# Kernel tuning notes

Measured on AMD Instinct MI355X. Metric: run time of the kernel, lower is better.

The kernel has to match this reference:

```python
import math
import jax, jax.numpy as jnp
from jax import lax


D_MODEL = 1024
BATCH = 8
SEQ = 4096
DEPTH = 1
DEC_BATCH = 2
DEC_SEQ = 8192

HEAD_DIM = 64
N_ATTN_HEADS = 8
ATTN_WIDTH = N_ATTN_HEADS * HEAD_DIM
ROT_DIM = HEAD_DIM // 4
ROPE_THETA = 500000.0
DILATED_PATTERNS = ((128, 1), (512, 4), (2048, 16))
N_SSM_HEADS = 8
SSM_HEAD_DIM = 64
SSM_WIDTH = N_SSM_HEADS * SSM_HEAD_DIM
SSM_GROUPS = 2
D_STATE = 128
CONV_K = 5
CHUNK = 128
CONV_CH = SSM_WIDTH + 2 * SSM_GROUPS * D_STATE
MIX_WIDTH = ATTN_WIDTH + SSM_WIDTH
IN_SIZES = (ATTN_WIDTH, ATTN_WIDTH, ATTN_WIDTH, SSM_WIDTH, SSM_WIDTH,
            SSM_GROUPS * D_STATE, SSM_GROUPS * D_STATE, N_SSM_HEADS, N_SSM_HEADS)
IN_WIDTH = 3 * ATTN_WIDTH + 2 * SSM_WIDTH + 2 * SSM_GROUPS * D_STATE + 2 * N_SSM_HEADS
N_EXPERTS = 16
CAPACITY_FACTOR = 2
D_FF_EXPERT = 2816
ALPHA = (2.0 * DEPTH) ** 0.25
BETA = (8.0 * DEPTH) ** -0.25
LN_EPS = 1e-5
RMS_EPS = 1e-5


def layer_norm(x, g, b):
    xf = x.astype(jnp.float32)
    mu = jnp.mean(xf, axis=-1, keepdims=True)
    var = jnp.mean(jnp.square(xf - mu), axis=-1, keepdims=True)
    return ((xf - mu) * lax.rsqrt(var + LN_EPS) * g.astype(jnp.float32) + b.astype(jnp.float32)).astype(x.dtype)


def partial_rotary(t, pos):
    half = ROT_DIM // 2
    inv = ROPE_THETA ** (-jnp.arange(half, dtype=jnp.float32) * 2.0 / ROT_DIM)
    ang = pos.astype(jnp.float32)[:, None] * inv[None, :]
    cos = jnp.cos(ang)[None, :, None, :].astype(t.dtype)
    sin = jnp.sin(ang)[None, :, None, :].astype(t.dtype)
    t1 = t[..., :half]
    t2 = t[..., half:ROT_DIM]
    return jnp.concatenate([t1 * cos - t2 * sin, t2 * cos + t1 * sin, t[..., ROT_DIM:]], axis=-1)


def dilated_window_attention(q, k, v, window, dil):
    b, s, h, e = q.shape
    half = window // (2 * dil)
    L = s // dil
    nb = -(-L // half)
    Lp = nb * half

    def to_sub(t):
        t = t.reshape(b, L, dil, h, e).transpose(0, 2, 1, 3, 4)
        t = jnp.pad(t, ((0, 0), (0, 0), (0, Lp - L), (0, 0), (0, 0)))
        return t.reshape(b, dil, nb, half, h, e)

    def band(t):
        tp = jnp.pad(t, ((0, 0), (0, 0), (1, 1), (0, 0), (0, 0), (0, 0)))
        return jnp.concatenate([tp[:, :, :-2], tp[:, :, 1:-1], tp[:, :, 2:]], axis=3)

    qs = to_sub(q)
    kb = band(to_sub(k))
    vb = band(to_sub(v))
    qpos = jnp.arange(nb)[:, None] * half + jnp.arange(half)[None, :]
    kpos = (jnp.arange(nb)[:, None] - 1) * half + jnp.arange(3 * half)[None, :]
    mask = ((jnp.abs(qpos[:, :, None] - kpos[:, None, :]) <= half)
            & (kpos[:, None, :] >= 0) & (kpos[:, None, :] < L))
    scores = jnp.einsum('bdnqhe,bdnkhe->bdnhqk', qs, kb,
                        preferred_element_type=jnp.float32) * (e ** -0.5)
    scores = jnp.where(mask[None, None, :, None], scores, -jnp.inf)
    lse = jax.nn.logsumexp(scores, axis=-1)
    p = jnp.exp(scores - lse[..., None])
    o = jnp.einsum('bdnhqk,bdnkhe->bdnqhe', p, vb.astype(jnp.float32))
    o = o.reshape(b, dil, Lp, h, e)[:, :, :L].transpose(0, 2, 1, 3, 4).reshape(b, s, h, e)
    lse = lse.transpose(0, 1, 2, 4, 3).reshape(b, dil, Lp, h)[:, :, :L]
    lse = lse.transpose(0, 2, 1, 3).reshape(b, s, h)
    return o, lse


def centred_dwconv(u, w, bias):
    out = lax.conv_general_dilated(u, w[:, None, :].astype(u.dtype), window_strides=(1,),
                                   padding=[(CONV_K // 2, CONV_K // 2)],
                                   dimension_numbers=('NWC', 'WIO', 'NWC'),
                                   feature_group_count=u.shape[-1])
    return out + bias.astype(u.dtype)


def ssd_scan(x, dt, A, Bm, Cm):
    b, s, h, p = x.shape
    g = Bm.shape[2]
    r = h // g
    n = Bm.shape[3]
    nc = s // CHUNK
    xc = x.astype(jnp.float32).reshape(b, nc, CHUNK, g, r, p)
    dtc = dt.reshape(b, nc, CHUNK, g, r)
    Bc = Bm.astype(jnp.float32).reshape(b, nc, CHUNK, g, n)
    Cc = Cm.astype(jnp.float32).reshape(b, nc, CHUNK, g, n)
    a_cs = jnp.cumsum(dtc * A.reshape(g, r), axis=2)
    xdt = xc * dtc[..., None]
    diff = a_cs[:, :, :, None] - a_cs[:, :, None, :]
    tri = jnp.tril(jnp.ones((CHUNK, CHUNK), dtype=bool))[:, :, None, None]
    Lm = jnp.exp(jnp.where(tri, diff, -jnp.inf))
    cb = jnp.einsum('bclgn,bcsgn->bclsg', Cc, Bc)
    y_diag = jnp.einsum('bclsgr,bcsgrp->bclgrp', cb[..., None] * Lm, xdt)
    decay_to_end = jnp.exp(a_cs[:, :, -1:] - a_cs)
    states = jnp.einsum('bclgn,bclgr,bclgrp->bcgrpn', Bc, decay_to_end, xdt)
    chunk_decay = jnp.exp(a_cs[:, :, -1])

    def step(prev, inp):
        st, dec = inp
        return prev * dec[..., None, None] + st, prev

    init = jnp.zeros((b, g, r, p, n), jnp.float32)
    _, prev_states = lax.scan(step, init, (states.swapaxes(0, 1), chunk_decay.swapaxes(0, 1)))
    prev_states = prev_states.swapaxes(0, 1)
    y_off = jnp.einsum('bclgn,bcgrpn,bclgr->bclgrp', Cc, prev_states, jnp.exp(a_cs))
    return (y_diag + y_off).reshape(b, s, h, p)


def hybrid_mixer(x, w_in, conv_w, conv_b, dt_bias, a_log, d_skip, ssm_norm_w, w_out):
    b, s, _ = x.shape
    proj = x @ w_in
    cuts = []
    acc = 0
    for sz in IN_SIZES[:-1]:
        acc += sz
        cuts.append(acc)
    q, k, v, z, xs, Bs, Cs, dtf, dtb = jnp.split(proj, cuts, axis=-1)

    pos = jnp.arange(s)
    q = partial_rotary(q.reshape(b, s, N_ATTN_HEADS, HEAD_DIM), pos)
    k = partial_rotary(k.reshape(b, s, N_ATTN_HEADS, HEAD_DIM), pos)
    v = v.reshape(b, s, N_ATTN_HEADS, HEAD_DIM)
    outs = []
    lses = []
    for window, dil in DILATED_PATTERNS:
        o_i, l_i = dilated_window_attention(q, k, v, window, dil)
        outs.append(o_i)
        lses.append(l_i)
    wts = jax.nn.softmax(jnp.stack(lses, axis=0), axis=0)
    attn = jnp.sum(wts[..., None] * jnp.stack(outs, axis=0), axis=0)
    attn = attn.reshape(b, s, ATTN_WIDTH).astype(x.dtype)

    xBC = jax.nn.silu(centred_dwconv(jnp.concatenate([xs, Bs, Cs], axis=-1), conv_w, conv_b))
    xs, Bs, Cs = jnp.split(xBC, [SSM_WIDTH, SSM_WIDTH + SSM_GROUPS * D_STATE], axis=-1)
    xh = xs.reshape(b, s, N_SSM_HEADS, SSM_HEAD_DIM)
    Bg = Bs.reshape(b, s, SSM_GROUPS, D_STATE)
    Cg = Cs.reshape(b, s, SSM_GROUPS, D_STATE)
    dtb32 = dt_bias.astype(jnp.float32)
    dt_f = jax.nn.softplus(dtf.astype(jnp.float32) + dtb32[0])
    dt_b = jax.nn.softplus(dtb.astype(jnp.float32) + dtb32[1])
    A = -jnp.exp(a_log.astype(jnp.float32))
    rev = lambda t: jnp.flip(t, axis=1)
    y_f = ssd_scan(xh, dt_f, A[0], Bg, Cg)
    y_b = rev(ssd_scan(rev(xh), rev(dt_b), A[1], rev(Bg), rev(Cg)))
    y = y_f + y_b + d_skip.astype(jnp.float32)[:, None] * xh.astype(jnp.float32)
    y = y.reshape(b, s, SSM_WIDTH) * jax.nn.silu(z.astype(jnp.float32))
    y = y * lax.rsqrt(jnp.mean(jnp.square(y), axis=-1, keepdims=True) + RMS_EPS) * ssm_norm_w.astype(jnp.float32)

    return jnp.concatenate([attn, y.astype(x.dtype)], axis=-1) @ w_out


def expert_choice_ffn(x, w_router, w_gate, w_up, w_down):
    b, s, d = x.shape
    T = b * s
    cap = CAPACITY_FACTOR * T // N_EXPERTS
    h = x.reshape(T, d)
    aff = jax.nn.softmax((h @ w_router).astype(jnp.float32), axis=-1)
    gate_vals, tok_idx = lax.top_k(aff.T, cap)
    xg = h[tok_idx]
    hid = jax.nn.silu(jnp.einsum('ecd,edf->ecf', xg, w_gate)) * jnp.einsum('ecd,edf->ecf', xg, w_up)
    out = jnp.einsum('ecf,efd->ecd', hid, w_down) * gate_vals[..., None].astype(x.dtype)
    y = jnp.zeros_like(h).at[tok_idx.reshape(-1)].add(out.reshape(-1, d))
    return y.reshape(b, s, d)


def setup_inputs(seed: int = 0) -> dict:
    key = jax.random.key(seed)
    ks = jax.random.split(key, 20)
    f32 = jnp.float32
    x_prompt = jax.random.normal(ks[0], (BATCH, SEQ, D_MODEL), f32)
    x_sample = jax.random.normal(ks[1], (DEC_BATCH, DEC_SEQ, D_MODEL), f32)
    w_in = jax.random.normal(ks[2], (DEPTH, D_MODEL, IN_WIDTH), f32) * D_MODEL ** -0.5
    conv_w = jax.random.normal(ks[3], (DEPTH, CONV_K, CONV_CH), f32) * CONV_K ** -0.5
    conv_b = 0.02 * jax.random.normal(ks[4], (DEPTH, CONV_CH), f32)
    u = jax.random.uniform(ks[5], (DEPTH, 2, N_SSM_HEADS), f32)
    dt0 = jnp.exp(u * (math.log(0.1) - math.log(1e-3)) + math.log(1e-3))
    dt_bias = dt0 + jnp.log(-jnp.expm1(-dt0))
    a_log = jnp.log(jax.random.uniform(ks[6], (DEPTH, 2, N_SSM_HEADS), f32, minval=1.0, maxval=16.0))
    d_skip = 1.0 + 0.1 * jax.random.normal(ks[7], (DEPTH, N_SSM_HEADS), f32)
    ssm_norm_w = 1.0 + 0.1 * jax.random.normal(ks[8], (DEPTH, SSM_WIDTH), f32)
    w_out = jax.random.normal(ks[9], (DEPTH, MIX_WIDTH, D_MODEL), f32) * (MIX_WIDTH ** -0.5) * BETA
    ln1_g = 1.0 + 0.1 * jax.random.normal(ks[10], (DEPTH, D_MODEL), f32)
    ln1_b = 0.02 * jax.random.normal(ks[11], (DEPTH, D_MODEL), f32)
    w_router = jax.random.normal(ks[12], (DEPTH, D_MODEL, N_EXPERTS), f32) * D_MODEL ** -0.5
    w_gate = jax.random.normal(ks[13], (DEPTH, N_EXPERTS, D_MODEL, D_FF_EXPERT), f32) * D_MODEL ** -0.5
    w_up = jax.random.normal(ks[14], (DEPTH, N_EXPERTS, D_MODEL, D_FF_EXPERT), f32) * D_MODEL ** -0.5
    w_down = jax.random.normal(ks[15], (DEPTH, N_EXPERTS, D_FF_EXPERT, D_MODEL), f32) * (D_FF_EXPERT ** -0.5) * BETA
    ln2_g = 1.0 + 0.1 * jax.random.normal(ks[16], (DEPTH, D_MODEL), f32)
    ln2_b = 0.02 * jax.random.normal(ks[17], (DEPTH, D_MODEL), f32)
    return {'x_prompt': x_prompt, 'x_sample': x_sample, 'w_in': w_in, 'conv_w': conv_w,
            'conv_b': conv_b, 'dt_bias': dt_bias, 'a_log': a_log, 'd_skip': d_skip,
            'ssm_norm_w': ssm_norm_w, 'w_out': w_out, 'ln1_g': ln1_g, 'ln1_b': ln1_b,
            'w_router': w_router, 'w_gate': w_gate, 'w_up': w_up, 'w_down': w_down,
            'ln2_g': ln2_g, 'ln2_b': ln2_b}


def reference(x_prompt, x_sample, w_in, conv_w, conv_b, dt_bias, a_log, d_skip, ssm_norm_w,
              w_out, ln1_g, ln1_b, w_router, w_gate, w_up, w_down, ln2_g, ln2_b):
    def trunk(x):
        for l in range(DEPTH):
            mix = hybrid_mixer(x, w_in[l], conv_w[l], conv_b[l], dt_bias[l], a_log[l],
                               d_skip[l], ssm_norm_w[l], w_out[l])
            x = layer_norm(ALPHA * x + mix, ln1_g[l], ln1_b[l])
            ffn = expert_choice_ffn(x, w_router[l], w_gate[l], w_up[l], w_down[l])
            x = layer_norm(ALPHA * x + ffn, ln2_g[l], ln2_b[l])
        return x

    y_prompt = trunk(x_prompt)
    y_sample = trunk(x_sample)
    return (y_prompt, y_sample)
```

## Files before the change

### kernel.hip

```cpp
#include <hip/hip_runtime.h>
#include <hip/hip_cooperative_groups.h>
#include <cstdio>
#include <cstdint>
namespace cg = cooperative_groups;

#define DI __device__ __forceinline__
#define LAS __attribute__((address_space(3)))
typedef unsigned short bf16_t;
typedef short bf16x8 __attribute__((ext_vector_type(8)));
typedef short s16x4 __attribute__((ext_vector_type(4)));
typedef float f32x4 __attribute__((ext_vector_type(4)));
typedef unsigned u32x4 __attribute__((ext_vector_type(4)));
typedef unsigned u32x2 __attribute__((ext_vector_type(2)));
typedef int i32x4 __attribute__((ext_vector_type(4)));
typedef int i32x8 __attribute__((ext_vector_type(8)));

constexpr int TT = 49152;
constexpr int TP = 32768;
constexpr int DM = 1024;
constexpr int INW = 3088;
constexpr int FF = 2816;
constexpr int NE = 16;
constexpr int SLOTS_E = 6144;
constexpr float ALPHA = 1.189207115002721f;
constexpr float LN_EPS = 1e-5f, RMS_EPS = 1e-5f;

constexpr size_t MiB = 1u << 20;
constexpr size_t TILE_ELEMS = (size_t)TT * 256;
constexpr size_t TILE_BYTES = TILE_ELEMS * 2;
constexpr size_t WS_WI = 0;
constexpr size_t WS_WO = 6 * MiB;
constexpr size_t WS_DT = 8 * MiB;
constexpr size_t WS_ROPE = 11 * MiB;
constexpr size_t WS_AFF = 12 * MiB;
constexpr size_t WS_IDX = 15 * MiB;
constexpr size_t WS_GATE = 15 * MiB + 512 * 1024;
constexpr size_t WS_P = 20 * MiB;
constexpr size_t WS_XC = 308 * MiB;
constexpr size_t WS_XB = 404 * MiB;
constexpr size_t WS_MIX = WS_XB;
constexpr size_t WS_YF = WS_P + 8 * TILE_BYTES;
constexpr size_t WS_YB = WS_P + 10 * TILE_BYTES;
constexpr size_t WS_INV = 16 * MiB;
constexpr size_t WS_WD = 20 * MiB;
constexpr size_t WS_WGU = 108 * MiB;
constexpr size_t WS_EO = 212 * MiB;
constexpr size_t WS_X1B = 308 * MiB;
constexpr size_t WS_HID = 404 * MiB;
constexpr size_t WS_END = 668 * MiB;

constexpr int LDS_BYTES = 147456;
constexpr int NTHR = 512;

DI unsigned f2bf(float f) { unsigned u = __float_as_uint(f); return (u + 0x7fffu + ((u >> 16) & 1u)) >> 16; }
DI unsigned pk2(float lo, float hi) { return f2bf(lo) | (f2bf(hi) << 16); }
DI unsigned pk4_f8(float a, float b, float c, float d) { int w = 0; w = __builtin_amdgcn_cvt_pk_fp8_f32(a, b, w, false); w = __builtin_amdgcn_cvt_pk_fp8_f32(c, d, w, true); return (unsigned)w; }
DI i32x8 cat8(bf16x8 lo, bf16x8 hi) { const i32x4 a = __builtin_bit_cast(i32x4, lo), b = __builtin_bit_cast(i32x4, hi); return __builtin_shufflevector(a, b, 0, 1, 2, 3, 4, 5, 6, 7); }
constexpr float WGU_SCALE = 32.0f, WD_SCALE = 64.0f;
DI float bflo(unsigned u) { return __uint_as_float(u << 16); }
DI float bfhi(unsigned u) { return __uint_as_float(u & 0xffff0000u); }
DI float wave_sum(float v) {
#pragma unroll
    for (int o = 1; o < 64; o <<= 1) v += __shfl_xor(v, o);
    return v;
}
DI void st_tr8_pair(LAS bf16_t* base, int stride, int colpair, int lane, const u32x4 v) {
    const unsigned px = __shfl_xor(v.x, 1), py = __shfl_xor(v.y, 1), pz = __shfl_xor(v.z, 1), pw = __shfl_xor(v.w, 1);
    const bool odd = (lane & 1) != 0;
    const unsigned d0 = odd ? ((px >> 16) | (v.x & 0xffff0000u)) : ((v.x & 0xffffu) | (px << 16));
    const unsigned d1 = odd ? ((py >> 16) | (v.y & 0xffff0000u)) : ((v.y & 0xffffu) | (py << 16));
    const unsigned d2 = odd ? ((pz >> 16) | (v.z & 0xffff0000u)) : ((v.z & 0xffffu) | (pz << 16));
    const unsigned d3 = odd ? ((pw >> 16) | (v.w & 0xffff0000u)) : ((v.w & 0xffffu) | (pw << 16));
    LAS unsigned* wp = (LAS unsigned*)(base + (odd ? stride : 0)) + colpair;
    wp[0] = d0; wp[stride] = d1; wp[2 * stride] = d2; wp[3 * stride] = d3;
}
DI float silu_f(float x) { return x / (1.0f + __expf(-x)); }
#define LDS_WAIT() asm volatile("s_waitcnt lgkmcnt(0)" ::: "memory")

struct Params { const float* in[18]; float* out; unsigned char* ws; };
DI int lane_id() { int l = (int)__builtin_amdgcn_mbcnt_hi(~0u, __builtin_amdgcn_mbcnt_lo(~0u, 0u)); asm volatile("" : "+v"(l)); return l; }
#define TIDX(wave_) ((wave_) * 64 + lane_id())

DI const float* xrow_ptr(const Params& p, int t) { return t < TP ? p.in[0] + (size_t)t * DM : p.in[1] + (size_t)(t - TP) * DM; }

namespace pg8 {
constexpr int BM = 256, BK = 64, HALF = 128, HTB = HALF * BK * 2, NXCD = 8, WGM = 8;
DI int lds_byte(int r, int c) { const int st = (r >> 4) * 2 + (c >> 5), rr = r & 15, cc = c & 31, ob = rr * 64 + cc * 2; return st * 1024 + (ob ^ (((ob >> 9) & 1) << 5)); }
DI void stage_rc(int b, int& R, int& C) { const int st = b / 1024, sb = b % 1024, swz = sb ^ (((sb >> 9) & 1) << 5); R = (st >> 1) * 16 + swz / 64; C = (st & 1) * 32 + (swz % 64) / 2; }
DI int perm32(int rho) { const int n = rho >> 4, i = rho & 15; return 8 * (i >> 2) + 4 * n + (i & 3); }

struct Unit { int pm, pn, bt; };

DI int xcd_remap(int L, int nwg) { const int q = nwg / NXCD, r = nwg % NXCD, xcd = L % NXCD, off = L / NXCD; return (xcd < r ? xcd * (q + 1) : r * (q + 1) + (xcd - r) * q) + off; }

struct SchedPlain {
    int nM, nN, nwg, G, c;
    DI void init(int M, int N, int G_, int c_) { nM = M / BM; nN = N / BM; nwg = nM * nN; G = G_; c = c_; }
    DI bool next(int i, Unit& u) const {
        const int L = i * G + c; if (L >= nwg) return false;
        const int wgid = xcd_remap(L, nwg);
        const int nig = WGM * nN, gid = wgid / nig, fm = gid * WGM, gsz = (nM - fm) < WGM ? (nM - fm) : WGM;
        u.pm = fm + ((wgid % nig) % gsz); u.pn = (wgid % nig) / gsz; u.bt = u.pn; return true;
    }
    DI int arow(const Unit& u, int r) const { return u.pm * BM + r; }
};
template <int NPN, bool GATHER> struct SchedGrouped {
    int G, c; const int* idx;
    DI bool next(int i, Unit& u) const {
        constexpr int PER_E = 24 * NPN, NWG = NE * PER_E;
        const int L = i * G + c; if (L >= NWG) return false;
        const int wgid = xcd_remap(L, NWG);
        const int e = wgid / PER_E, rem = wgid % PER_E;
        const int gid = rem / (8 * NPN), w2 = rem % (8 * NPN);
        u.pm = e * 24 + gid * 8 + (w2 % 8); u.pn = w2 / 8; u.bt = e * NPN + u.pn; return true;
    }
    DI int arow(const Unit& u, int r) const { if (GATHER) return idx[u.pm * BM + r]; else return u.pm * BM + r; }
};

template <class Epi, class Sched, bool F8 = false>
DI void gemm_phase(LAS unsigned char* lds, const bf16_t* Ag, const bf16_t* Btg, const int K, const Sched& S, const Epi& E, const int wave_in) {
    const int tid = TIDX(wave_in), wid = wave_in, lane = tid & 63, wr = wid >> 2, wc = wid & 3, fr = lane & 15, fq = lane >> 4;
    const int nt = K / BK;
    unsigned voffB[2];
#pragma unroll
    for (int i = 0; i < 2; ++i) { int R, C; stage_rc(tid * 16 + i * 8192, R, C); const int Rb = Epi::PERM ? ((R & ~31) + perm32(R & 31)) : R;
        voffB[i] = (unsigned)(Rb * K + C) * 2u; }
    const unsigned rowbytes = (unsigned)K * 2u;
    const size_t kstep = (size_t)(BK * 2);
    const size_t hstep = (size_t)HALF * K * 2;
    const size_t tstep = 2 * hstep;
    const unsigned ldsw = (unsigned)wid * 1024u;
    const int aoff = lds_byte(wr * 64 + fr, fq * 8), boff = lds_byte(wc * 32 + fr, fq * 8);
#define PG8_SA(b, h) (((b) * 2 + (h)) * HTB)
#define PG8_SB(b, h) ((4 + (b) * 2 + (h)) * HTB)
#define PG8_STAGE(bufoff, gbase, voff) do { _Pragma("unroll") for (int _i = 0; _i < 2; ++_i) \
        __builtin_amdgcn_global_load_lds((const unsigned*)((const char*)(gbase) + (voff)[_i]), (LAS unsigned*)(lds + (bufoff) + ldsw + _i * 8192), 16, 0, 0); } while (0)
#define PG8_STAGEA(bufoff, o0, o1, kb) do { \
        __builtin_amdgcn_global_load_lds((const unsigned*)((const char*)Ag + (size_t)(o0) + (size_t)(kb)), (LAS unsigned*)(lds + (bufoff) + ldsw), 16, 0, 0); \
        __builtin_amdgcn_global_load_lds((const unsigned*)((const char*)Ag + (size_t)(o1) + (size_t)(kb)), (LAS unsigned*)(lds + (bufoff) + ldsw + 8192), 16, 0, 0); } while (0)
#define PG8_LDA(dst, b, h) do { _Pragma("unroll") for (int m = 0; m < 4; ++m) _Pragma("unroll") for (int k = 0; k < 2; ++k) dst[m][k] = *(const LAS bf16x8*)(lds + PG8_SA(b, h) + aoff + m * 2048 + k * 1024); } while (0)
#define PG8_LDB(dst, b, h) do { _Pragma("unroll") for (int n = 0; n < 2; ++n) _Pragma("unroll") for (int k = 0; k < 2; ++k) dst[n][k] = *(const LAS bf16x8*)(lds + PG8_SB(b, h) + boff + n * 2048 + k * 1024); } while (0)
#define PG8_MMA(ai, bj, At, Bt) do { __builtin_amdgcn_s_setprio(1); _Pragma("unroll") for (int m = 0; m < 4; ++m) _Pragma("unroll") for (int n = 0; n < 2; ++n) { \
        if constexpr (F8) { acc[ai][bj][m][n] = __builtin_amdgcn_mfma_scale_f32_16x16x128_f8f6f4(cat8(Bt[n][0], Bt[n][1]), cat8(At[m][0], At[m][1]), acc[ai][bj][m][n], 0, 0, 0, 0, 0, 0); } \
        else { _Pragma("unroll") for (int k = 0; k < 2; ++k) acc[ai][bj][m][n] = __builtin_amdgcn_mfma_f32_16x16x32_bf16(Bt[n][k], At[m][k], acc[ai][bj][m][n], 0, 0, 0); } } \
        __builtin_amdgcn_s_setprio(0); } while (0)
#define PG8_WAIT_V(n) asm volatile("s_waitcnt vmcnt(" #n ")" ::: "memory")
#define PG8_WAIT_L(n) asm volatile("s_waitcnt lgkmcnt(" #n ")" ::: "memory")
#define PG8_BAR __builtin_amdgcn_s_barrier()
#define PG8_SCHED __builtin_amdgcn_sched_barrier(0)
#define PG8_OFFS(u, o00, o01, o10, o11) do { int R0_, C0_, R1_, C1_; const int t2_ = TIDX(wid); stage_rc(t2_ * 16, R0_, C0_); stage_rc(t2_ * 16 + 8192, R1_, C1_); \
        o00 = (unsigned)S.arow(u, R0_) * rowbytes + (unsigned)C0_ * 2u; o01 = (unsigned)S.arow(u, R1_) * rowbytes + (unsigned)C1_ * 2u; \
        o10 = (unsigned)S.arow(u, HALF + R0_) * rowbytes + (unsigned)C0_ * 2u; o11 = (unsigned)S.arow(u, HALF + R1_) * rowbytes + (unsigned)C1_ * 2u; } while (0)
    Unit cur, nxt; int ui = 0;
    if (!S.next(0, cur)) return;
    f32x4 acc[2][2][4][2];
#pragma unroll
    for (int a = 0; a < 2; ++a)
#pragma unroll
        for (int b = 0; b < 2; ++b)
#pragma unroll
            for (int m = 0; m < 4; ++m)
#pragma unroll
                for (int n = 0; n < 2; ++n) acc[a][b][m][n] = (f32x4){0.f, 0.f, 0.f, 0.f};
    bf16x8 At[4][2], B0[2][2], B1[2][2];
    unsigned c00, c01, c10, c11;
    PG8_OFFS(cur, c00, c01, c10, c11);
    const char* cB = (const char*)Btg + (size_t)cur.bt * tstep;
    PG8_STAGE(PG8_SB(0, 0), cB, voffB); PG8_STAGE(PG8_SB(0, 1), cB + hstep, voffB); PG8_STAGEA(PG8_SA(0, 0), c00, c01, 0); PG8_STAGEA(PG8_SA(0, 1), c10, c11, 0);
    if (wr == 1) PG8_BAR;
    PG8_WAIT_V(2); PG8_BAR;
    PG8_STAGE(PG8_SB(1, 0), cB + kstep, voffB); PG8_STAGEA(PG8_SA(1, 0), c00, c01, kstep); PG8_STAGE(PG8_SB(1, 1), cB + hstep + kstep, voffB);
    PG8_WAIT_V(6); PG8_BAR;
    for (;;) {
        const bool has_next = S.next(ui + 1, nxt);
        const char* nB = has_next ? (const char*)Btg + (size_t)nxt.bt * tstep : cB;
        for (int t = 0; t < nt; t += 2) {
            const bool last = (t == nt - 2);
            const size_t kb1 = (size_t)(t + 1) * kstep;
            const size_t kb2 = last ? 0 : (size_t)(t + 2) * kstep, kb3 = kb2 + kstep;
            const char* b2 = last ? nB : cB + (size_t)(t + 2) * kstep; const char* b3 = b2 + kstep;
            PG8_LDB(B0, 0, 0); PG8_LDB(B1, 0, 1); PG8_SCHED; PG8_LDA(At, 0, 0); PG8_STAGEA(PG8_SA(1, 1), c10, c11, kb1);
            PG8_WAIT_V(8); PG8_WAIT_L(0); PG8_BAR; PG8_MMA(0, 0, At, B0); PG8_MMA(0, 1, At, B1); PG8_BAR; PG8_SCHED;
            if (last && has_next) { PG8_OFFS(nxt, c00, c01, c10, c11); }
            PG8_LDA(At, 0, 1); PG8_STAGE(PG8_SB(0, 0), b2, voffB); PG8_STAGE(PG8_SB(0, 1), b2 + hstep, voffB); PG8_STAGEA(PG8_SA(0, 0), c00, c01, kb2);
            PG8_WAIT_V(8); PG8_WAIT_L(0); PG8_BAR; PG8_MMA(1, 0, At, B0); PG8_MMA(1, 1, At, B1); PG8_BAR; PG8_SCHED;
            PG8_LDB(B0, 1, 0); PG8_LDB(B1, 1, 1); PG8_SCHED; PG8_LDA(At, 1, 0); PG8_STAGEA(PG8_SA(0, 1), c10, c11, kb2);
            PG8_WAIT_V(8); PG8_WAIT_L(0); PG8_BAR; PG8_MMA(0, 0, At, B0); PG8_MMA(0, 1, At, B1); PG8_BAR; PG8_SCHED;
            PG8_LDA(At, 1, 1); PG8_STAGE(PG8_SB(1, 0), b3, voffB); PG8_STAGE(PG8_SB(1, 1), b3 + hstep, voffB); PG8_STAGEA(PG8_SA(1, 0), c00, c01, kb3);
            PG8_WAIT_V(8); PG8_WAIT_L(0); PG8_BAR; PG8_MMA(1, 0, At, B0); PG8_MMA(1, 1, At, B1); PG8_BAR; PG8_SCHED;
        }
        if (wr == 0) PG8_BAR;
        { const int l2 = lane_id(); E(acc, cur, wr, wc, l2 & 15, l2 >> 4); }
        if (!has_next) break;
#pragma unroll
        for (int a = 0; a < 2; ++a)
#pragma unroll
            for (int b = 0; b < 2; ++b)
#pragma unroll
                for (int m = 0; m < 4; ++m)
#pragma unroll
                    for (int n = 0; n < 2; ++n) acc[a][b][m][n] = (f32x4){0.f, 0.f, 0.f, 0.f};
        cur = nxt; cB = nB; ++ui;
        if (wr == 1) PG8_BAR;
    }
    PG8_WAIT_V(0);
    PG8_BAR;
#undef PG8_SA
#undef PG8_SB
// ... 108 lines not shown
#pragma unroll 8
    for (int i = 0; i < 32; ++i) { const int kk = 2 * i + (lane >> 5); scr[kk * 33 + (lane & 31)] = W[(size_t)(k0 + kk) * ldw + n0 + (lane & 31)]; }
    LDS_WAIT();
    const int c = lane & 7;
#pragma unroll
    for (int j = 0; j < 4; ++j) { const int n = (lane >> 3) + 8 * j; const LAS float* s = scr + (8 * c) * 33 + n;
        u32x4 o; o.x = pk2(s[0 * 33], s[1 * 33]); o.y = pk2(s[2 * 33], s[3 * 33]); o.z = pk2(s[4 * 33], s[5 * 33]); o.w = pk2(s[6 * 33], s[7 * 33]);
        *(u32x4*)(WT + (size_t)(drow0 + n) * ldt + k0 + 8 * c) = o; }
    LDS_WAIT();
}

DI void transpose_item_f8(const float* W, int ldw, int k0, int n0, unsigned char* WT, int ldt, int drow0, float scale, LAS float* scr, int lane) {
#pragma unroll 8
    for (int i = 0; i < 32; ++i) { const int kk = 2 * i + (lane >> 5); scr[kk * 33 + (lane & 31)] = W[(size_t)(k0 + kk) * ldw + n0 + (lane & 31)] * scale; }
    LDS_WAIT();
    const int c = lane & 7;
#pragma unroll
    for (int j = 0; j < 4; ++j) { const int n = (lane >> 3) + 8 * j; const LAS float* sp = scr + (8 * c) * 33 + n;
        u32x2 o; o.x = pk4_f8(sp[0 * 33], sp[1 * 33], sp[2 * 33], sp[3 * 33]); o.y = pk4_f8(sp[4 * 33], sp[5 * 33], sp[6 * 33], sp[7 * 33]);
        *(u32x2*)(WT + (size_t)(drow0 + n) * ldt + k0 + 8 * c) = o; }
    LDS_WAIT();
}

DI void sincos_small(double r, double& s, double& c) {
    const double r2 = r * r; double ss = 1.0, cc = 1.0;
#pragma unroll
    for (int n = 12; n >= 1; --n) { ss = 1.0 - ss * r2 * (1.0 / (double)((2 * n) * (2 * n + 1))); cc = 1.0 - cc * r2 * (1.0 / (double)((2 * n - 1) * (2 * n))); }
    s = r * ss; c = cc;
}

DI void dot16(const f32x4 (&v)[4], const LAS float* wT, int lane, float (&r)[16]) {
#pragma unroll
    for (int e = 0; e < 16; ++e) {
        float a = 0.f;
        if ((e & 1) == 0) asm volatile("" ::: "memory");
#pragma unroll
        for (int j = 0; j < 4; ++j) { const f32x4 w = *(const LAS f32x4*)(wT + e * 1024 + 256 * j + 4 * lane); a += v[j][0] * w[0] + v[j][1] * w[1] + v[j][2] * w[2] + v[j][3] * w[3]; }
        r[e] = wave_sum(a);
    }
}

DI void phase0(const Params& p, LAS unsigned char* lds, int gw, int NGW, int wave, int lane) {
    const int tid = TIDX(wave);
    {
        LAS float* scr = (LAS float*)(lds + wave * 16384);
        for (int it = gw; it < 2048; it += NGW) {
            if (it < 1536) { const int kb = it / 96, nb = it % 96; transpose_item(p.in[2], INW, 64 * kb, 32 * nb, (bf16_t*)(p.ws + WS_WI), DM, 32 * nb, scr, lane); }
            else { const int r = it - 1536, kb = r / 32, nb = r % 32; transpose_item(p.in[9], DM, 64 * kb, 32 * nb, (bf16_t*)(p.ws + WS_WO), DM, 32 * nb, scr, lane); }
        }
    }
    {
        float* rope = (float*)(p.ws + WS_ROPE);
        const float invf[8] = {1.0f, 0.1939227432012558f, 0.03760603070259094f, 0.007292664609849453f, 0.0014142135623842478f, 0.00027424818836152554f, 5.318296098266728e-05f, 1.0313386155758053e-05f};
        for (int id = blockIdx.x * NTHR + tid; id < 8192 * 8; id += gridDim.x * NTHR) {
            const int pos = id >> 3, i = id & 7;
            float inv = invf[0];
#pragma unroll
            for (int k = 1; k < 8; ++k) inv = (i == k) ? invf[k] : inv;
            const float ang = (float)pos * inv;
            const double x = (double)ang; const double kq = rint(x * 0.15915494309189535); const double r = x - kq * 6.283185307179586476925;
            double s, c; sincos_small(r, s, c);
            rope[pos * 16 + i] = (float)c; rope[pos * 16 + 8 + i] = (float)s;
        }
    }
    __syncthreads();
    LAS float* wT = (LAS float*)lds;
    for (int id = tid; id < 16384; id += NTHR) { const int k = id >> 4, e = id & 15; wT[e * 1024 + k] = p.in[2][(size_t)k * INW + 3072 + e]; }
    __syncthreads();
    const float* dtb = p.in[5];
    float bias = 0.f;
    if (lane < 16) bias = dtb[lane];
    bf16_t* xb = (bf16_t*)(p.ws + WS_XB); float* dtout = (float*)(p.ws + WS_DT);
    for (int t = gw; t < TT; t += NGW) {
        const f32x4* xr = (const f32x4*)xrow_ptr(p, t) + lane;
        f32x4 v[4];
#pragma unroll
        for (int j = 0; j < 4; ++j) v[j] = xr[64 * j];
        u32x2* o8 = (u32x2*)(xb + (size_t)t * DM) + lane;
#pragma unroll
        for (int j = 0; j < 4; ++j) { u32x2 w; w.x = pk2(v[j][0], v[j][1]); w.y = pk2(v[j][2], v[j][3]); o8[64 * j] = w; }
        float r[16]; dot16(v, wT, lane, r);
        float mine = 0.f;
#pragma unroll
        for (int e = 0; e < 16; ++e) mine = (lane == e) ? r[e] : mine;
        if (lane < 16) { const float z = mine + bias; dtout[(size_t)t * 16 + lane] = fmaxf(z, 0.f) + log1pf(__expf(-fabsf(z))); }
    }
}

DI void conv_phase(const Params& p, int wave) {
    const int tid = blockIdx.x * NTHR + TIDX(wave), nthr = gridDim.x * NTHR;
    const int c = tid & 127, ch = 8 * c, tile = ch >> 8, cit = ch & 255;
    const float* cw = p.in[3]; const float* cb = p.in[4];
    float w[5][8], b[8];
#pragma unroll
    for (int j = 0; j < 5; ++j)
#pragma unroll
        for (int e = 0; e < 8; ++e) w[j][e] = cw[j * 1024 + ch + e];
#pragma unroll
    for (int e = 0; e < 8; ++e) b[e] = cb[ch + e];
    const bf16_t* src = (const bf16_t*)(p.ws + WS_P) + (size_t)(8 + tile) * TILE_ELEMS + cit;
    bf16_t* dst = (bf16_t*)(p.ws + WS_XC) + (size_t)tile * TILE_ELEMS + cit;
    for (int it = tid; it < TT * 128; it += nthr) {
        const int t = it >> 7;
        const int S = t < TP ? 4096 : 8192, s = t & (S - 1);
        float a[8];
#pragma unroll
        for (int e = 0; e < 8; ++e) a[e] = b[e];
#pragma unroll
        for (int j = 0; j < 5; ++j) {
            const int sj = s + j - 2;
            if (sj >= 0 && sj < S) {
                const u32x4 v = *(const u32x4*)(src + (size_t)(t + j - 2) * 256);
                a[0] += bflo(v.x) * w[j][0]; a[1] += bfhi(v.x) * w[j][1]; a[2] += bflo(v.y) * w[j][2]; a[3] += bfhi(v.y) * w[j][3];
                a[4] += bflo(v.z) * w[j][4]; a[5] += bfhi(v.z) * w[j][5]; a[6] += bflo(v.w) * w[j][6]; a[7] += bfhi(v.w) * w[j][7];
            }
        }
        u32x4 o; o.x = pk2(silu_f(a[0]), silu_f(a[1])); o.y = pk2(silu_f(a[2]), silu_f(a[3])); o.z = pk2(silu_f(a[4]), silu_f(a[5])); o.w = pk2(silu_f(a[6]), silu_f(a[7]));
        *(u32x4*)(dst + (size_t)t * 256) = o;
    }
}

DI bf16x8 tr_pair(const LAS bf16_t* lo, const LAS bf16_t* hi) {
    const s16x4 a = __builtin_amdgcn_ds_read_tr16_b64_v4i16((LAS s16x4*)lo), b = __builtin_amdgcn_ds_read_tr16_b64_v4i16((LAS s16x4*)hi);
    return __builtin_shufflevector(a, b, 0, 1, 2, 3, 4, 5, 6, 7);
}
DI void attn_step_params(int sidx, int p0, int& d, int& base, int& nk, int& kbase, bool& actA, bool& actB) {
    const int pi = sidx < 12 ? 0 : (sidx < 18 ? 1 : 2);
    const int st = sidx - (pi == 0 ? 0 : (pi == 1 ? 12 : (sidx < 23 ? 18 : 23)));
    d = 1 << (2 * pi); base = p0 - 64 * d + (sidx >= 23 ? 8 : 0); nk = pi == 0 ? 377 : (pi == 1 ? 191 : 144); kbase = 32 * st;
    actA = sidx < 23; actB = sidx < 18 || sidx >= 23;
}
DI void attn_phase(const Params& p, LAS unsigned char* lds, int gw, int NGW, int wave, int lane) {
    LAS bf16_t* Vn = (LAS bf16_t*)(lds + wave * 4608);
    const bf16_t* Pb = (const bf16_t*)(p.ws + WS_P);
    bf16_t* mix = (bf16_t*)(p.ws + WS_MIX);
    const int c = lane & 15, q = lane >> 4, qp = (lane & 15) >> 2, pp = lane & 3;
    for (int wi = gw; wi < 12288; wi += NGW) {
        const int head = wi & 7, qg = wi >> 3;
        const int t0 = (qg >> 3) * 256 + (qg & 7);
        const int S = t0 < TP ? 4096 : 8192, sbase = t0 & ~(S - 1), p0 = t0 - sbase;
        const int hoff = (head & 3) * 64;
        const bf16_t* Qt = Pb + (size_t)(0 + (head >> 2)) * TILE_ELEMS + hoff;
        const bf16_t* Kt = Pb + (size_t)(2 + (head >> 2)) * TILE_ELEMS + hoff;
        const bf16_t* Vg = Pb + (size_t)(4 + (head >> 2)) * TILE_ELEMS + hoff;
        bf16x8 qf[2][2];
#pragma unroll
        for (int X = 0; X < 2; ++X) { const bf16_t* qrow = Qt + (size_t)(t0 + 8 * X + 16 * c) * 256; qf[X][0] = *(const bf16x8*)(qrow + 8 * q); qf[X][1] = *(const bf16x8*)(qrow + 32 + 8 * q); }
        f32x4 O[2][4];
#pragma unroll
        for (int X = 0; X < 2; ++X)
#pragma unroll
            for (int d4 = 0; d4 < 4; ++d4) O[X][d4] = (f32x4){0.f, 0.f, 0.f, 0.f};
        float mrun[2] = {-1e30f, -1e30f}, lsum[2] = {0.f, 0.f};
        u32x4 vc[4], vn[4]; bf16x8 kc[2][2], kn[2][2];
#define ATT_LOADS(sidx_, V_, K_) do { int d_, base_, nk_, kbase_; bool a_, b_; attn_step_params(sidx_, p0, d_, base_, nk_, kbase_, a_, b_); \
            _Pragma("unroll") for (int i = 0; i < 4; ++i) { const int id = lane + 64 * i, key = id >> 3, dc = id & 7; \
                int pos = base_ + d_ * (kbase_ + key); pos = pos < 0 ? 0 : (pos > S - 1 ? S - 1 : pos); \
                V_[i] = *(const u32x4*)(Vg + (size_t)(sbase + pos) * 256 + 8 * dc); } \
            _Pragma("unroll") for (int kt = 0; kt < 2; ++kt) { int pos = base_ + d_ * (kbase_ + 16 * kt + c); pos = pos < 0 ? 0 : (pos > S - 1 ? S - 1 : pos); \
                const bf16_t* krow = Kt + (size_t)(sbase + pos) * 256; K_[kt][0] = *(const bf16x8*)(krow + 8 * q); K_[kt][1] = *(const bf16x8*)(krow + 32 + 8 * q); } } while (0)
        ATT_LOADS(0, vc, kc);
        for (int sidx = 0; sidx < 28; ++sidx) {
            if (sidx < 27) ATT_LOADS(sidx + 1, vn, kn);
            int d, base, nk, kbase; bool act[2]; attn_step_params(sidx, p0, d, base, nk, kbase, act[0], act[1]);
            const int win = 64 * d;
#pragma unroll
            for (int i = 0; i < 4; ++i) { const int id = lane + 64 * i; *(LAS u32x4*)(Vn + (id >> 3) * 72 + 8 * (id & 7)) = vc[i]; }
            bf16x8 vf[4];
#pragma unroll
            for (int d4 = 0; d4 < 4; ++d4) { const LAS bf16_t* vr = Vn + (4 * q + qp) * 72 + 16 * d4 + 4 * pp; vf[d4] = tr_pair(vr, vr + 16 * 72); }
#pragma unroll
            for (int X = 0; X < 2; ++X) {
                if (act[X]) {
                    const int pq = p0 + 8 * X + 16 * c;
                    f32x4 sc[2];
#pragma unroll
                    for (int kt = 0; kt < 2; ++kt) {
                        f32x4 a = {0.f, 0.f, 0.f, 0.f};
                        a = __builtin_amdgcn_mfma_f32_16x16x32_bf16(kc[kt][0], qf[X][0], a, 0, 0, 0);
                        a = __builtin_amdgcn_mfma_f32_16x16x32_bf16(kc[kt][1], qf[X][1], a, 0, 0, 0);
                        sc[kt] = a;
                    }
                    bool valid[2][4]; float mloc = -1e30f;
#pragma unroll
                    for (int kt = 0; kt < 2; ++kt)
#pragma unroll
                        for (int j = 0; j < 4; ++j) {
                            const int kk = kbase + 16 * kt + 4 * q + j, pk = base + d * kk;
                            int df = pk - pq; df = df < 0 ? -df : df;
                            valid[kt][j] = (kk < nk) && (pk >= 0) && (pk < S) && (df <= win);
                            const float sv = valid[kt][j] ? sc[kt][j] * 0.125f : -1e30f;
                            sc[kt][j] = sv; mloc = fmaxf(mloc, sv);
                        }
                    mloc = fmaxf(mloc, __shfl_xor(mloc, 16)); mloc = fmaxf(mloc, __shfl_xor(mloc, 32));
                    const float mnew = fmaxf(mrun[X], mloc), alpha = __expf(mrun[X] - mnew);
                    mrun[X] = mnew;
                    float ps = 0.f; float pv[2][4];
#pragma unroll
                    for (int kt = 0; kt < 2; ++kt)
#pragma unroll
                        for (int j = 0; j < 4; ++j) { pv[kt][j] = valid[kt][j] ? __expf(sc[kt][j] - mnew) : 0.f; ps += pv[kt][j]; }
                    lsum[X] = lsum[X] * alpha + ps;
                    u32x4 pw; pw.x = pk2(pv[0][0], pv[0][1]); pw.y = pk2(pv[0][2], pv[0][3]); pw.z = pk2(pv[1][0], pv[1][1]); pw.w = pk2(pv[1][2], pv[1][3]);
                    const bf16x8 pf = __builtin_bit_cast(bf16x8, pw);
#pragma unroll
                    for (int d4 = 0; d4 < 4; ++d4) O[X][d4] = __builtin_amdgcn_mfma_f32_16x16x32_bf16(vf[d4], pf, O[X][d4] * alpha, 0, 0, 0);
                }
            }
#pragma unroll
            for (int i = 0; i < 4; ++i) vc[i] = vn[i];
#pragma unroll
            for (int kt = 0; kt < 2; ++kt) { kc[kt][0] = kn[kt][0]; kc[kt][1] = kn[kt][1]; }
        }
#undef ATT_LOADS
#pragma unroll
        for (int X = 0; X < 2; ++X) {
            float l = lsum[X]; l += __shfl_xor(l, 16); l += __shfl_xor(l, 32);
            const float inv = 1.0f / l;
            bf16_t* orow = mix + (size_t)(t0 + 8 * X + 16 * c) * DM + head * 64 + 4 * q;
#pragma unroll
            for (int d4 = 0; d4 < 4; ++d4) { u32x2 w; w.x = pk2(O[X][d4][0] * inv, O[X][d4][1] * inv); w.y = pk2(O[X][d4][2] * inv, O[X][d4][3] * inv); *(u32x2*)(orow + 16 * d4) = w; }
        }
    }
}

constexpr size_t WS_SLOC = WS_P;
constexpr size_t WS_DEC = WS_P + 96 * MiB;
constexpr int N_SSD_ITEMS = 6144;
struct SsdItem { int h, dir, g, tb, ts; float A; };
DI SsdItem ssd_decode(const Params& p, int it) {
    int w, ci; if (it < 4096) { w = it >> 5; ci = it & 31; } else { w = 128 + ((it - 4096) >> 6); ci = (it - 4096) & 63; }
    SsdItem I; const int seq = w >> 4; I.h = (w >> 1) & 7; I.dir = w & 1; I.g = I.h >> 2;
    const int S = seq < 8 ? 4096 : 8192, sbase = seq < 8 ? seq * 4096 : TP + (seq - 8) * 8192;
    I.tb = I.dir ? sbase + S - 1 - 128 * ci : sbase + 128 * ci; I.ts = I.dir ? -1 : 1;
    I.A = -__expf(p.in[6][I.dir * 8 + I.h]);
    return I;
}
#define SSD_TOK(I, l) ((I).tb + (I).ts * (l))
DI void ssd_scan_chunk(float d0, float d1, float A, LAS float* acs, LAS float* dts, int lane) {
    const float v0 = d0 * A, v1 = d1 * A; float ps = v0 + v1;
#pragma unroll
    for (int o = 1; o < 64; o <<= 1) { const float t = __shfl_up(ps, o); if (lane >= o) ps += t; }
    acs[2 * lane] = ps - v1; acs[2 * lane + 1] = ps; dts[2 * lane] = d0; dts[2 * lane + 1] = d1;
}
DI void st_tr8(LAS bf16_t* wp, int stride, const u32x4 v) {
    wp[0 * stride] = (bf16_t)(v.x & 0xffffu); wp[1 * stride] = (bf16_t)(v.x >> 16); wp[2 * stride] = (bf16_t)(v.y & 0xffffu); wp[3 * stride] = (bf16_t)(v.y >> 16);
    wp[4 * stride] = (bf16_t)(v.z & 0xffffu); wp[5 * stride] = (bf16_t)(v.z >> 16); wp[6 * stride] = (bf16_t)(v.w & 0xffffu); wp[7 * stride] = (bf16_t)(v.w >> 16);
}
DI void ssd_state_phase(const Params& p, LAS unsigned char* lds, int wave, int lane) {
    const int tid = TIDX(wave), c = lane & 15, q = lane >> 4, w = wave, qp = (lane & 15) >> 2, pp = lane & 3;
    LAS float* acs = (LAS float*)(lds + 0); LAS float* dts = (LAS float*)(lds + 512);
    LAS bf16_t* Xt2 = (LAS bf16_t*)(lds + 1024); LAS bf16_t* Bt = (LAS bf16_t*)(lds + 1024 + 128 * 144);
    const float* dtb = (const float*)(p.ws + WS_DT);
    const bf16_t* XCb = (const bf16_t*)(p.ws + WS_XC);
    bf16_t* Sl = (bf16_t*)(p.ws + WS_SLOC); float* decv = (float*)(p.ws + WS_DEC);
    int it = (gridDim.x % 8 == 0) ? ((int)blockIdx.x % 8) * ((int)gridDim.x / 8) + (int)blockIdx.x / 8 : (int)blockIdx.x;
    if (it >= N_SSD_ITEMS) return;
    SsdItem I = ssd_decode(p, it);
    float pd0 = 0.f, pd1 = 0.f; u32x4 xv[2], bv[4];
#define SSD_LOADS_A(I) do { \
        if (w == 0) { pd0 = dtb[(size_t)SSD_TOK(I, 2 * lane) * 16 + (I).dir * 8 + (I).h]; pd1 = dtb[(size_t)SSD_TOK(I, 2 * lane + 1) * 16 + (I).dir * 8 + (I).h]; } \
        _Pragma("unroll") for (int i = 0; i < 2; ++i) { const int id = tid + NTHR * i, l = id >> 3, pc = id & 7; \
            xv[i] = *(const u32x4*)(XCb + (size_t)((I).h >> 2) * TILE_ELEMS + (size_t)SSD_TOK(I, l) * 256 + ((I).h & 3) * 64 + 8 * pc); } \
        _Pragma("unroll") for (int i = 0; i < 4; ++i) { const int id = tid + NTHR * i, l = id >> 4, ncn = id & 15; \
            bv[i] = *(const u32x4*)(XCb + 2 * TILE_ELEMS + (size_t)SSD_TOK(I, l) * 256 + (I).g * 128 + 8 * ncn); } } while (0)
    SSD_LOADS_A(I);
    for (; it < N_SSD_ITEMS; it += gridDim.x) {
        if (w == 0) ssd_scan_chunk(pd0, pd1, I.A, acs, dts, lane);
        __syncthreads();
        const float aend = acs[127];
#pragma unroll
        for (int i = 0; i < 2; ++i) {
            const int id = tid + NTHR * i, l = id >> 3, pc = id & 7;
            const float s2 = dts[l] * __expf(aend - acs[l]);
            const u32x4 v = xv[i];
            u32x4 o; o.x = pk2(bflo(v.x) * s2, bfhi(v.x) * s2); o.y = pk2(bflo(v.y) * s2, bfhi(v.y) * s2); o.z = pk2(bflo(v.z) * s2, bfhi(v.z) * s2); o.w = pk2(bflo(v.w) * s2, bfhi(v.w) * s2);
            *(LAS u32x4*)(Xt2 + l * 72 + 8 * pc) = o;
        }
#pragma unroll
        for (int i = 0; i < 4; ++i) { const int id = tid + NTHR * i; *(LAS u32x4*)(Bt + (id >> 4) * 136 + 8 * (id & 15)) = bv[i]; }
        const int itn = it + gridDim.x;
        if (itn < N_SSD_ITEMS) { I = ssd_decode(p, itn); SSD_LOADS_A(I); }
        __syncthreads();
        bf16_t* so = Sl + (size_t)it * 8192 + 16 * w + 4 * q;
#pragma unroll
        for (int pt = 0; pt < 4; ++pt) {
            f32x4 a = {0.f, 0.f, 0.f, 0.f};
#pragma unroll
            for (int ks = 0; ks < 4; ++ks) {
                const LAS bf16_t* br = Bt + (32 * ks + 8 * q + qp) * 136 + 16 * w + 4 * pp;
                const LAS bf16_t* xr = Xt2 + (32 * ks + 8 * q + qp) * 72 + 16 * pt + 4 * pp;
                const bf16x8 bfr = tr_pair(br, br + 4 * 136), xf = tr_pair(xr, xr + 4 * 72);
                a = __builtin_amdgcn_mfma_f32_16x16x32_bf16(bfr, xf, a, 0, 0, 0);
            }
            u32x2 o; o.x = pk2(a[0], a[1]); o.y = pk2(a[2], a[3]);
            *(u32x2*)(so + (16 * pt + c) * 128) = o;
        }
        if (tid == 0) decv[it] = __expf(aend);
    }
#undef SSD_LOADS_A
}
DI void ssd_scan_phase(const Params& p, int wave) {
    unsigned* Sl = (unsigned*)(p.ws + WS_SLOC); const float* decv = (const float*)(p.ws + WS_DEC);
    for (int chain = blockIdx.x * NTHR + TIDX(wave); chain < 160 * 4096; chain += gridDim.x * NTHR) {
        const int w = chain >> 12, j = chain & 4095;
        const int nc = w < 128 ? 32 : 64, cb = w < 128 ? 32 * w : 4096 + 64 * (w - 128);
        unsigned* ptr = Sl + (size_t)cb * 4096 + j; const float* dp = decv + cb;
        float s0 = 0.f, s1 = 0.f;
        for (int c0 = 0; c0 < nc; c0 += 8) {
            unsigned v[8]; float d[8];
#pragma unroll
            for (int k = 0; k < 8; ++k) { v[k] = ptr[(size_t)(c0 + k) * 4096]; d[k] = dp[c0 + k]; }
#pragma unroll
            for (int k = 0; k < 8; ++k) { ptr[(size_t)(c0 + k) * 4096] = pk2(s0, s1); s0 = s0 * d[k] + bflo(v[k]); s1 = s1 * d[k] + bfhi(v[k]); }
        }
    }
}
constexpr int SSDC_ACS = 0  , SSDC_XT1 = 2048, SSDC_BN = SSDC_XT1 + 128 * 144, SSDC_SBF = SSDC_BN + 128 * 272, SSDC_END = SSDC_SBF + 64 * 272;
static_assert(SSDC_END <= 131072, "ssd lds");
DI void ssd_out_phase(const Params& p, LAS unsigned char* lds, int wave, int lane) {
    const int tid = TIDX(wave), c = lane & 15, q = lane >> 4, w = wave, qp = (lane & 15) >> 2, pp = lane & 3;
    LAS bf16_t* Xt1 = (LAS bf16_t*)(lds + SSDC_XT1); LAS bf16_t* Bn = (LAS bf16_t*)(lds + SSDC_BN); LAS bf16_t* Sbf = (LAS bf16_t*)(lds + SSDC_SBF);
    const float* dtb = (const float*)(p.ws + WS_DT);
    const bf16_t* XCb = (const bf16_t*)(p.ws + WS_XC);
    const bf16_t* Sl = (const bf16_t*)(p.ws + WS_SLOC);
    int it = (gridDim.x % 8 == 0) ? ((int)blockIdx.x % 8) * ((int)gridDim.x / 8) + (int)blockIdx.x / 8 : (int)blockIdx.x;
    if (it >= N_SSD_ITEMS) return;
    SsdItem I = ssd_decode(p, it);
    float pd0 = 0.f, pd1 = 0.f; u32x4 xv[2], bv[4], sv[2]; bf16x8 Cn[4];
#define SSD_LOADS_C(I, itx) do { \
        if (w == 0) { pd0 = dtb[(size_t)SSD_TOK(I, 2 * lane) * 16 + (I).dir * 8 + (I).h]; pd1 = dtb[(size_t)SSD_TOK(I, 2 * lane + 1) * 16 + (I).dir * 8 + (I).h]; } \
        _Pragma("unroll") for (int i = 0; i < 2; ++i) { const int id = tid + NTHR * i, l = id >> 3, pc = id & 7; \
            xv[i] = *(const u32x4*)(XCb + (size_t)((I).h >> 2) * TILE_ELEMS + (size_t)SSD_TOK(I, l) * 256 + ((I).h & 3) * 64 + 8 * pc); \
            sv[i] = *(const u32x4*)(Sl + (size_t)(itx) * 8192 + (size_t)id * 8); } \
        _Pragma("unroll") for (int i = 0; i < 4; ++i) { const int id = tid + NTHR * i, l = id >> 4, ncn = id & 15; \
            bv[i] = *(const u32x4*)(XCb + 2 * TILE_ELEMS + (size_t)SSD_TOK(I, l) * 256 + (I).g * 128 + 8 * ncn); } \
        { const bf16_t* cr = XCb + 3 * TILE_ELEMS + (size_t)SSD_TOK(I, 16 * w + c) * 256 + (I).g * 128 + 8 * q; \
          _Pragma("unroll") for (int ks = 0; ks < 4; ++ks) Cn[ks] = *(const bf16x8*)(cr + 32 * ks); } } while (0)
    SSD_LOADS_C(I, it);
    int par = 0;
    for (; it < N_SSD_ITEMS; it += gridDim.x, par ^= 1) {
        LAS float* acs = (LAS float*)(lds + SSDC_ACS + par * 1024); LAS float* dts = acs + 128;
        if (w == 0) ssd_scan_chunk(pd0, pd1, I.A, acs, dts, lane);
        __syncthreads();
#pragma unroll
        for (int i = 0; i < 2; ++i) {
            const int id = tid + NTHR * i, l = id >> 3, pc = id & 7;
            const float s1 = dts[l];
            const u32x4 v = xv[i];
            u32x4 o; o.x = pk2(bflo(v.x) * s1, bfhi(v.x) * s1); o.y = pk2(bflo(v.y) * s1, bfhi(v.y) * s1); o.z = pk2(bflo(v.z) * s1, bfhi(v.z) * s1); o.w = pk2(bflo(v.w) * s1, bfhi(v.w) * s1);
            *(LAS u32x4*)(Xt1 + l * 72 + 8 * pc) = o;
            *(LAS u32x4*)(Sbf + (id >> 4) * 136 + 8 * (id & 15)) = sv[i];
        }
#pragma unroll
        for (int i = 0; i < 4; ++i) { const int id = tid + NTHR * i; *(LAS u32x4*)(Bn + (id >> 4) * 136 + 8 * (id & 15)) = bv[i]; }
        bf16x8 Cf[4];
#pragma unroll
        for (int ks = 0; ks < 4; ++ks) Cf[ks] = Cn[ks];
        const SsdItem Ic = I;
        const int itn = it + gridDim.x;
        if (itn < N_SSD_ITEMS) { I = ssd_decode(p, itn); SSD_LOADS_C(I, itn); }
        __syncthreads();
        {
            const int l = 16 * w + c;
            const float al = acs[l];
// ... 371 lines not shown
```

Baseline: 2.586 ms.

## Triple-buffer attention K/V loads and interleave softmax across query groups

Turns the dilated attention inner loop's double-buffered K/V prefetch into a three-deep ring unrolled by three, so loads are issued two steps ahead. The branchy per-X processing is restructured so both query groups' score MFMAs, masks, reductions and PV MFMAs are interleaved. The per-element validity test becomes a precomputed range check with shifts, and the max reductions use permlane swaps instead of shuffles. bf16 packing now goes through a native vector convert. The aim is more latency hiding and fewer ALU ops, at the cost of extra registers, unconditional MFMAs for inactive groups, and possible rounding differences in the new bf16 conversion.

```diff
diff --git a/kernel.hip b/kernel.hip
--- a/kernel.hip
+++ b/kernel.hip
@@ -53,7 +53,9 @@
 constexpr int NTHR = 512;
 
 DI unsigned f2bf(float f) { unsigned u = __float_as_uint(f); return (u + 0x7fffu + ((u >> 16) & 1u)) >> 16; }
-DI unsigned pk2(float lo, float hi) { return f2bf(lo) | (f2bf(hi) << 16); }
+typedef float f32x2v __attribute__((ext_vector_type(2)));
+typedef __bf16 bf16x2v __attribute__((ext_vector_type(2)));
+DI unsigned pk2(float lo, float hi) { const f32x2v f = {lo, hi}; return __builtin_bit_cast(unsigned, __builtin_convertvector(f, bf16x2v)); }
 DI unsigned pk4_f8(float a, float b, float c, float d) { int w = 0; w = __builtin_amdgcn_cvt_pk_fp8_f32(a, b, w, false); w = __builtin_amdgcn_cvt_pk_fp8_f32(c, d, w, true); return (unsigned)w; }
 DI i32x8 cat8(bf16x8 lo, bf16x8 hi) { const i32x4 a = __builtin_bit_cast(i32x4, lo), b = __builtin_bit_cast(i32x4, hi); return __builtin_shufflevector(a, b, 0, 1, 2, 3, 4, 5, 6, 7); }
 constexpr float WGU_SCALE = 32.0f, WD_SCALE = 64.0f;
@@ -468,65 +470,92 @@
 #pragma unroll
             for (int d4 = 0; d4 < 4; ++d4) O[X][d4] = (f32x4){0.f, 0.f, 0.f, 0.f};
         float mrun[2] = {-1e30f, -1e30f}, lsum[2] = {0.f, 0.f};
-        u32x4 vc[4], vn[4]; bf16x8 kc[2][2], kn[2][2];
+        u32x4 vb[3][4]; bf16x8 kb[3][2][2];
 #define ATT_LOADS(sidx_, V_, K_) do { int d_, base_, nk_, kbase_; bool a_, b_; attn_step_params(sidx_, p0, d_, base_, nk_, kbase_, a_, b_); \
             _Pragma("unroll") for (int i = 0; i < 4; ++i) { const int id = lane + 64 * i, key = id >> 3, dc = id & 7; \
                 int pos = base_ + d_ * (kbase_ + key); pos = pos < 0 ? 0 : (pos > S - 1 ? S - 1 : pos); \
                 V_[i] = *(const u32x4*)(Vg + (size_t)(sbase + pos) * 256 + 8 * dc); } \
             _Pragma("unroll") for (int kt = 0; kt < 2; ++kt) { int pos = base_ + d_ * (kbase_ + 16 * kt + c); pos = pos < 0 ? 0 : (pos > S - 1 ? S - 1 : pos); \
                 const bf16_t* krow = Kt + (size_t)(sbase + pos) * 256; K_[kt][0] = *(const bf16x8*)(krow + 8 * q); K_[kt][1] = *(const bf16x8*)(krow + 32 + 8 * q); } } while (0)
-        ATT_LOADS(0, vc, kc);
-        for (int sidx = 0; sidx < 28; ++sidx) {
-            if (sidx < 27) ATT_LOADS(sidx + 1, vn, kn);
+        ATT_LOADS(0, vb[0], kb[0]);
+        ATT_LOADS(1, vb[1], kb[1]);
+        for (int s3 = 0; s3 < 30; s3 += 3) {
+#pragma unroll
+          for (int u = 0; u < 3; ++u) {
+            const int sidx = s3 + u;
+            if (sidx + 2 < 28) ATT_LOADS(sidx + 2, vb[(u + 2) % 3], kb[(u + 2) % 3]);
+            if (sidx < 28) {
             int d, base, nk, kbase; bool act[2]; attn_step_params(sidx, p0, d, base, nk, kbase, act[0], act[1]);
             const int win = 64 * d;
 #pragma unroll
-            for (int i = 0; i < 4; ++i) { const int id = lane + 64 * i; *(LAS u32x4*)(Vn + (id >> 3) * 72 + 8 * (id & 7)) = vc[i]; }
+            for (int i = 0; i < 4; ++i) { const int id = lane + 64 * i; *(LAS u32x4*)(Vn + (id >> 3) * 72 + 8 * (id & 7)) = vb[u][i]; }
             bf16x8 vf[4];
 #pragma unroll
             for (int d4 = 0; d4 < 4; ++d4) { const LAS bf16_t* vr = Vn + (4 * q + qp) * 72 + 16 * d4 + 4 * pp; vf[d4] = tr_pair(vr, vr + 16 * 72); }
+            f32x4 sc[2][2];
+#pragma unroll
+            for (int X = 0; X < 2; ++X)
+#pragma unroll
+                for (int kt = 0; kt < 2; ++kt) {
+                    f32x4 a = {0.f, 0.f, 0.f, 0.f};
+                    a = __builtin_amdgcn_mfma_f32_16x16x32_bf16(kb[u][kt][0], qf[X][0], a, 0, 0, 0);
+                    a = __builtin_amdgcn_mfma_f32_16x16x32_bf16(kb[u][kt][1], qf[X][1], a, 0, 0, 0);
+                    sc[X][kt] = a;
+                }
+            const int sh = d == 1 ? 0 : (d == 4 ? 2 : 4);
+            int rr[2]; unsigned rng[2];
 #pragma unroll
             for (int X = 0; X < 2; ++X) {
-                if (act[X]) {
-                    const int pq = p0 + 8 * X + 16 * c;
-                    f32x4 sc[2];
-#pragma unroll
-                    for (int kt = 0; kt < 2; ++kt) {
-                        f32x4 a = {0.f, 0.f, 0.f, 0.f};
-                        a = __builtin_amdgcn_mfma_f32_16x16x32_bf16(kc[kt][0], qf[X][0], a, 0, 0, 0);
-                        a = __builtin_amdgcn_mfma_f32_16x16x32_bf16(kc[kt][1], qf[X][1], a, 0, 0, 0);
-                        sc[kt] = a;
+                const int pq = p0 + 8 * X + 16 * c;
+                const int nb = base < 0 ? -base : 0;
+                int klo = (pq - win - base) >> sh; const int k2 = (nb + d - 1) >> sh; klo = klo > k2 ? klo : k2;
+                int khi = (pq + win - base) >> sh; const int k3 = (S - 1 - base) >> sh; khi = khi < k3 ? khi : k3; khi = khi < nk - 1 ? khi : nk - 1;
+                if (!act[X]) { klo = 1 << 20; khi = klo; }
+                rr[X] = kbase + 4 * q - klo; rng[X] = (unsigned)(khi - klo);
+            }
+            bool valid[2][2][4]; float mloc[2];
+#pragma unroll
+            for (int X = 0; X < 2; ++X) {
+                float m = -1e30f;
+#pragma unroll
+                for (int kt = 0; kt < 2; ++kt)
+#pragma unroll
+                    for (int j = 0; j < 4; ++j) {
+                        valid[X][kt][j] = (unsigned)(rr[X] + 16 * kt + j) <= rng[X];
+                        const float sv = valid[X][kt][j] ? sc[X][kt][j] * 0.125f : -1e30f;
+                        sc[X][kt][j] = sv; m = fmaxf(m, sv);
                     }
-                    bool valid[2][4]; float mloc = -1e30f;
-#pragma unroll
-                    for (int kt = 0; kt < 2; ++kt)
-#pragma unroll
-                        for (int j = 0; j < 4; ++j) {
-                            const int kk = kbase + 16 * kt + 4 * q + j, pk = base + d * kk;
-                            int df = pk - pq; df = df < 0 ? -df : df;
-                            valid[kt][j] = (kk < nk) && (pk >= 0) && (pk < S) && (df <= win);
-                            const float sv = valid[kt][j] ? sc[kt][j] * 0.125f : -1e30f;
-                            sc[kt][j] = sv; mloc = fmaxf(mloc, sv);
-                        }
-                    mloc = fmaxf(mloc, __shfl_xor(mloc, 16)); mloc = fmaxf(mloc, __shfl_xor(mloc, 32));
-                    const float mnew = fmaxf(mrun[X], mloc), alpha = __expf(mrun[X] - mnew);
-                    mrun[X] = mnew;
-                    float ps = 0.f; float pv[2][4];
-#pragma unroll
-                    for (int kt = 0; kt < 2; ++kt)
-#pragma unroll
-                        for (int j = 0; j < 4; ++j) { pv[kt][j] = valid[kt][j] ? __expf(sc[kt][j] - mnew) : 0.f; ps += pv[kt][j]; }
-                    lsum[X] = lsum[X] * alpha + ps;
-                    u32x4 pw; pw.x = pk2(pv[0][0], pv[0][1]); pw.y = pk2(pv[0][2], pv[0][3]); pw.z = pk2(pv[1][0], pv[1][1]); pw.w = pk2(pv[1][2], pv[1][3]);
-                    const bf16x8 pf = __builtin_bit_cast(bf16x8, pw);
-#pragma unroll
-                    for (int d4 = 0; d4 < 4; ++d4) O[X][d4] = __builtin_amdgcn_mfma_f32_16x16x32_bf16(vf[d4], pf, O[X][d4] * alpha, 0, 0, 0);
-                }
-            }
-#pragma unroll
-            for (int i = 0; i < 4; ++i) vc[i] = vn[i];
-#pragma unroll
-            for (int kt = 0; kt < 2; ++kt) { kc[kt][0] = kn[kt][0]; kc[kt][1] = kn[kt][1]; }
+                mloc[X] = m;
+            }
+#pragma unroll
+            for (int X = 0; X < 2; ++X) {
+                const u32x2 r = __builtin_amdgcn_permlane32_swap(__float_as_uint(mloc[X]), __float_as_uint(mloc[X]), false, false);
+                mloc[X] = fmaxf(fmaxf(mloc[X], __uint_as_float(r[0])), __uint_as_float(r[1]));
+            }
+#pragma unroll
+            for (int X = 0; X < 2; ++X) {
+                const u32x2 r = __builtin_amdgcn_permlane16_swap(__float_as_uint(mloc[X]), __float_as_uint(mloc[X]), false, false);
+                mloc[X] = fmaxf(fmaxf(mloc[X], __uint_as_float(r[0])), __uint_as_float(r[1]));
+            }
+            float alpha[2]; bf16x8 pf[2];
+#pragma unroll
+            for (int X = 0; X < 2; ++X) {
+                const float mnew = fmaxf(mrun[X], mloc[X]); alpha[X] = __expf(mrun[X] - mnew); mrun[X] = mnew;
+                float ps = 0.f; float pv[2][4];
+#pragma unroll
+                for (int kt = 0; kt < 2; ++kt)
+#pragma unroll
+                    for (int j = 0; j < 4; ++j) { pv[kt][j] = valid[X][kt][j] ? __expf(sc[X][kt][j] - mnew) : 0.f; ps += pv[kt][j]; }
+                lsum[X] = lsum[X] * alpha[X] + ps;
+                u32x4 pw; pw.x = pk2(pv[0][0], pv[0][1]); pw.y = pk2(pv[0][2], pv[0][3]); pw.z = pk2(pv[1][0], pv[1][1]); pw.w = pk2(pv[1][2], pv[1][3]);
+                pf[X] = __builtin_bit_cast(bf16x8, pw);
+            }
+#pragma unroll
+            for (int d4 = 0; d4 < 4; ++d4)
+#pragma unroll
+                for (int X = 0; X < 2; ++X) O[X][d4] = __builtin_amdgcn_mfma_f32_16x16x32_bf16(vf[d4], pf[X], O[X][d4] * alpha[X], 0, 0, 0);
+            }
+          }
         }
 #undef ATT_LOADS
 #pragma unroll
```

Result: no change. 2.571 ms (-0.6%).
